# Performance work log

Measured on AMD Instinct MI355X. Metric: run time of the kernel, lower is better.

## Reference

```python
import jax, jax.numpy as jnp
from jax import lax
import numpy as np

D_MODEL = 1024
BATCH = 32
SEQ = 256
DEPTH = 2
DEC_BATCH = 8
DEC_SEQ = 4096
PAST_LEN = 512

GRID_W = 64
D_A = 512
CONV_A = 31
D_B = 512
CONV_B = 3
N_HEADS = 8
HEAD_DIM = 64
D_C = N_HEADS * HEAD_DIM
WIN_ROWS = 8
WIN_COLS = 16
Q_BLOCK_COLS = 16
K_BLOCK_COLS = 32
N_COL_BLOCKS = GRID_W // Q_BLOCK_COLS
D_FF = 2816
N_MOD = 9
N_IN = 2 * D_A + 3 * D_B + 3 * D_C + 3 * D_MODEL
CTX_Q_BLOCK = 128
EPS = 1e-6
NEG_INF = -1e30


def _rms(x, g):
    xf = x.astype(jnp.float32)
    y = xf * lax.rsqrt(jnp.mean(jnp.square(xf), axis=-1, keepdims=True) + EPS)
    return (y * g.astype(jnp.float32)).astype(x.dtype)


def _layer_norm(x, g, b):
    xf = x.astype(jnp.float32)
    mu = jnp.mean(xf, axis=-1, keepdims=True)
    xc = xf - mu
    y = xc * lax.rsqrt(jnp.mean(jnp.square(xc), axis=-1, keepdims=True) + EPS)
    return (y * g.astype(jnp.float32) + b.astype(jnp.float32)).astype(x.dtype)


def _swiglu(u, w_gate, w_up, w_down):
    return (jax.nn.silu(u @ w_gate) * (u @ w_up)) @ w_down


def _modulation(cvec, w_ada, b_ada):
    m = (jax.nn.silu(cvec) @ w_ada + b_ada).reshape(cvec.shape[0], N_MOD, D_MODEL)
    return [m[:, i][:, None, :] for i in range(N_MOD)]


def _dwconv(x, w, b=None):
    k = w.shape[0]
    y = lax.conv_general_dilated(
        x, w[:, None, :].astype(x.dtype), window_strides=(1,),
        padding=[(k // 2, k // 2)], dimension_numbers=('NWC', 'WIO', 'NWC'),
        feature_group_count=x.shape[-1])
    return y if b is None else y + b


def _project(u, w_in):
    sizes = [D_A, D_A, D_B, D_B, D_B, D_C, D_C, D_C, D_MODEL, D_MODEL]
    idx = [int(i) for i in np.cumsum(sizes)]
    return jnp.split(u @ w_in, idx, axis=-1)


def _heads(t):
    return t.reshape(*t.shape[:-1], N_HEADS, HEAD_DIM)


def _context_attention(q, k, v):
    b, t = q.shape[:2]
    scale = HEAD_DIM ** -0.5
    qb = q.reshape(b, t // CTX_Q_BLOCK, CTX_Q_BLOCK, N_HEADS, HEAD_DIM).transpose(1, 0, 2, 3, 4)

    def block(qi):
        s = jnp.einsum('bqhd,bkhd->bhqk', qi, k).astype(jnp.float32) * scale
        p = jax.nn.softmax(s, axis=-1).astype(v.dtype)
        return jnp.einsum('bhqk,bkhd->bqhd', p, v)

    o = lax.map(block, qb)
    return o.transpose(1, 0, 2, 3, 4).reshape(b, t, D_C)


def _neighbourhood_attention(q, k, v, k_ctx, v_ctx, rpb):
    b, t = q.shape[:2]
    rows = t // GRID_W
    kr = min(WIN_ROWS, rows)
    n_loc = kr * K_BLOCK_COLS
    scale = HEAD_DIM ** -0.5
    qg = q.reshape(b, rows, N_COL_BLOCKS, Q_BLOCK_COLS, N_HEADS, HEAD_DIM)
    kg = k.reshape(b, rows, GRID_W, N_HEADS, HEAD_DIM)
    vg = v.reshape(b, rows, GRID_W, N_HEADS, HEAD_DIM)
    q_cols = np.arange(GRID_W).reshape(N_COL_BLOCKS, Q_BLOCK_COLS)
    win_start = np.clip(q_cols - WIN_COLS // 2, 0, GRID_W - WIN_COLS)
    blk_start = np.clip(np.arange(N_COL_BLOCKS) * Q_BLOCK_COLS - WIN_COLS // 2, 0, GRID_W - K_BLOCK_COLS)
    k_cols = blk_start[:, None] + np.arange(K_BLOCK_COLS)
    kc = k_cols[:, None, :]
    col_valid = (kc >= win_start[..., None]) & (kc < win_start[..., None] + WIN_COLS)
    mask = jnp.asarray(np.broadcast_to(col_valid[:, :, None, :],
                                       (N_COL_BLOCKS, Q_BLOCK_COLS, kr, K_BLOCK_COLS))
                       .reshape(N_COL_BLOCKS, Q_BLOCK_COLS, n_loc))
    dc = np.clip(kc - q_cols[..., None], -(WIN_COLS - 1), WIN_COLS - 1) + WIN_COLS - 1
    col_bias = rpb[:, :, dc]

    def row(r):
        rs = jnp.clip(r - kr // 2, 0, rows - kr)
        k_rows = lax.dynamic_slice_in_dim(kg, rs, kr, axis=1)
        v_rows = lax.dynamic_slice_in_dim(vg, rs, kr, axis=1)
        k_loc = jnp.take(k_rows, k_cols, axis=2).transpose(0, 2, 1, 3, 4, 5).reshape(
            b, N_COL_BLOCKS, n_loc, N_HEADS, HEAD_DIM)
        v_loc = jnp.take(v_rows, k_cols, axis=2).transpose(0, 2, 1, 3, 4, 5).reshape(
            b, N_COL_BLOCKS, n_loc, N_HEADS, HEAD_DIM)
        dr = rs + jnp.arange(kr) - r + WIN_ROWS - 1
        bias = jnp.take(col_bias, dr, axis=1).transpose(0, 2, 3, 1, 4).reshape(
            N_HEADS, N_COL_BLOCKS, Q_BLOCK_COLS, n_loc)
        qr = lax.dynamic_index_in_dim(qg, r, axis=1, keepdims=False)
        s_loc = jnp.einsum('bjqhd,bjkhd->bhjqk', qr, k_loc).astype(jnp.float32) * scale \
            + bias.astype(jnp.float32)
        s_loc = jnp.where(mask, s_loc, NEG_INF)
        s_ctx = jnp.einsum('bjqhd,bphd->bhjqp', qr, k_ctx).astype(jnp.float32) * scale
        p = jax.nn.softmax(jnp.concatenate([s_loc, s_ctx], axis=-1), axis=-1).astype(v.dtype)
        o = jnp.einsum('bhjqk,bjkhd->bjqhd', p[..., :n_loc], v_loc) \
            + jnp.einsum('bhjqp,bphd->bjqhd', p[..., n_loc:], v_ctx)
        return o.reshape(b, GRID_W, N_HEADS, HEAD_DIM)

    o = lax.map(row, jnp.arange(rows))
    return o.transpose(1, 0, 2, 3, 4).reshape(b, t, D_C)


def _layer(x, mods, p, ctx_kv):
    sh1, sc1, g1, sh2, sc2, g2, sh3, sc3, g3 = mods
    u = _rms(x, p['g_ff1']) * (1 + sc1) + sh1
    x = x + 0.5 * g1 * _swiglu(u, p['w_ff1_gate'], p['w_ff1_up'], p['w_ff1_down'])

    u = _rms(x, p['g_mix']) * (1 + sc2) + sh2
    a_val, a_gate, b_g, c_g, h_b, q, k, v, ga, gb, gc = _project(u, p['w_in'])
    ha = _dwconv(a_val * jax.nn.sigmoid(a_gate), p['conv_a_w'], p['conv_a_b'])
    ya = jax.nn.silu(_layer_norm(ha, p['ln_a_g'], p['ln_a_b'])) @ p['w_a_out']
    yb = (b_g * _dwconv(c_g * h_b, p['conv_b_w'])) @ p['w_b_out']
    q = _rms(_heads(q), p['q_norm_g'])
    k = _rms(_heads(k), p['k_norm_g'])
    v = _heads(v)
    if ctx_kv is None:
        o = _context_attention(q, k, v)
        new_kv = (k, v)
    else:
        o = _neighbourhood_attention(q, k, v, ctx_kv[0], ctx_kv[1], p['rpb'])
        new_kv = None
    yc = o @ p['w_c_out']
    m = jax.nn.sigmoid(ga) * ya + jax.nn.sigmoid(gb) * yb + jax.nn.sigmoid(gc) * yc
    x = x + g2 * (m @ p['w_merge'])

    u = _rms(x, p['g_ff2']) * (1 + sc3) + sh3
    x = x + 0.5 * g3 * _swiglu(u, p['w_ff2_gate'], p['w_ff2_up'], p['w_ff2_down'])
    return x, new_kv


def setup_inputs(seed: int = 0) -> dict:
    key = jax.random.key(seed)
    ks = jax.random.split(key, 32)
    f32 = jnp.float32

    def nrm(k, shape, scale):
        return jax.random.normal(k, shape, f32) * scale

    L, D = DEPTH, D_MODEL
    return {
        "x_prompt": nrm(ks[0], (BATCH, SEQ, D), 1.0),
        "x_sample": nrm(ks[1], (DEC_BATCH, DEC_SEQ, D), 1.0),
        "cache_k": nrm(ks[2], (DEC_BATCH, DEPTH, PAST_LEN, N_HEADS, HEAD_DIM), 1.0),
        "cache_v": nrm(ks[3], (DEC_BATCH, DEPTH, PAST_LEN, N_HEADS, HEAD_DIM), 1.0),
        "c": nrm(ks[4], (DEC_BATCH, D), 1.0),
        "c_ctx": nrm(ks[5], (D,), 1.0),
        "w_ada": nrm(ks[6], (L, D, N_MOD * D), 0.5 * D ** -0.5),
        "b_ada": nrm(ks[7], (L, N_MOD * D), 0.02),
        "g_ff1": 1.0 + nrm(ks[8], (L, D), 0.02),
        "w_ff1_gate": nrm(ks[9], (L, D, D_FF), D ** -0.5),
        "w_ff1_up": nrm(ks[10], (L, D, D_FF), D ** -0.5),
        "w_ff1_down": nrm(ks[11], (L, D_FF, D), D_FF ** -0.5),
        "g_mix": 1.0 + nrm(ks[12], (L, D), 0.02),
        "w_in": nrm(ks[13], (L, D, N_IN), D ** -0.5),
        "conv_a_w": nrm(ks[14], (L, CONV_A, D_A), CONV_A ** -0.5),
        "conv_a_b": nrm(ks[15], (L, D_A), 0.02),
        "ln_a_g": 1.0 + nrm(ks[16], (L, D_A), 0.02),
        "ln_a_b": nrm(ks[17], (L, D_A), 0.02),
        "w_a_out": nrm(ks[18], (L, D_A, D), D_A ** -0.5),
        "conv_b_w": nrm(ks[19], (L, CONV_B, D_B), CONV_B ** -0.5),
        "w_b_out": nrm(ks[20], (L, D_B, D), D_B ** -0.5),
        "q_norm_g": 1.0 + nrm(ks[21], (L, HEAD_DIM), 0.02),
        "k_norm_g": 1.0 + nrm(ks[22], (L, HEAD_DIM), 0.02),
        "rpb": nrm(ks[23], (L, N_HEADS, 2 * WIN_ROWS - 1, 2 * WIN_COLS - 1), 0.1),
        "w_c_out": nrm(ks[24], (L, D_C, D), D_C ** -0.5),
        "w_merge": nrm(ks[25], (L, D, D), D ** -0.5),
        "g_ff2": 1.0 + nrm(ks[26], (L, D), 0.02),
        "w_ff2_gate": nrm(ks[27], (L, D, D_FF), D ** -0.5),
        "w_ff2_up": nrm(ks[28], (L, D, D_FF), D ** -0.5),
        "w_ff2_down": nrm(ks[29], (L, D_FF, D), D_FF ** -0.5),
    }


def reference(x_prompt, x_sample, cache_k, cache_v, c, c_ctx, w_ada, b_ada,
              g_ff1, w_ff1_gate, w_ff1_up, w_ff1_down, g_mix, w_in,
              conv_a_w, conv_a_b, ln_a_g, ln_a_b, w_a_out, conv_b_w, w_b_out,
              q_norm_g, k_norm_g, rpb, w_c_out, w_merge,
              g_ff2, w_ff2_gate, w_ff2_up, w_ff2_down):
    h_ctx = x_prompt
    h_lat = x_sample
    new_ks = []
    new_vs = []
    for l in range(DEPTH):
        p = {
            'g_ff1': g_ff1[l], 'w_ff1_gate': w_ff1_gate[l], 'w_ff1_up': w_ff1_up[l],
            'w_ff1_down': w_ff1_down[l], 'g_mix': g_mix[l], 'w_in': w_in[l],
            'conv_a_w': conv_a_w[l], 'conv_a_b': conv_a_b[l], 'ln_a_g': ln_a_g[l],
            'ln_a_b': ln_a_b[l], 'w_a_out': w_a_out[l], 'conv_b_w': conv_b_w[l],
            'w_b_out': w_b_out[l], 'q_norm_g': q_norm_g[l], 'k_norm_g': k_norm_g[l],
            'rpb': rpb[l], 'w_c_out': w_c_out[l], 'w_merge': w_merge[l],
            'g_ff2': g_ff2[l], 'w_ff2_gate': w_ff2_gate[l], 'w_ff2_up': w_ff2_up[l],
            'w_ff2_down': w_ff2_down[l],
        }
        mods_ctx = _modulation(c_ctx[None, :], w_ada[l], b_ada[l])
        mods_lat = _modulation(c, w_ada[l], b_ada[l])
        h_ctx, kv = _layer(h_ctx, mods_ctx, p, None)
        new_ks.append(kv[0])
        new_vs.append(kv[1])
        h_lat, _ = _layer(h_lat, mods_lat, p, (cache_k[:, l], cache_v[:, l]))
    new_k = jnp.stack(new_ks, axis=1)
    new_v = jnp.stack(new_vs, axis=1)
    return (h_ctx, h_lat, new_k, new_v)
```

## Files before the change

kernel.hip:

```cpp
#include <hip/hip_runtime.h>
#include <hip/hip_cooperative_groups.h>
#include <cstdio>
#include <cstdint>
namespace cg = cooperative_groups;

#define LAS __attribute__((address_space(3)))
typedef unsigned short bf16_t;
typedef short bf16x8 __attribute__((ext_vector_type(8)));
typedef short s16x4 __attribute__((ext_vector_type(4)));
typedef float f32x4 __attribute__((ext_vector_type(4)));
typedef unsigned u32x4 __attribute__((ext_vector_type(4)));
typedef unsigned u32x2 __attribute__((ext_vector_type(2)));

constexpr int DM = 1024, NCTX = 8192, NLAT = 32768, MTOK = NCTX + NLAT;
constexpr int DFF = 2816, NIN = 7168, NMODV = 9, MODW = 9 * 1024;
constexpr int NWAVES = 8, NTHR = 512;
constexpr float EPS = 1e-6f;

constexpr size_t MiB = 1u << 20;
constexpr size_t WS_MODS = 1 * MiB;
constexpr size_t WS_W = 2 * MiB;
constexpr size_t W_GU1 = WS_W, W_D1 = W_GU1 + 11 * MiB, W_IN = W_D1 + 11 * MiB / 2, W_B = W_IN + 14 * MiB, W_C = W_B + MiB, W_A = W_C + MiB,
                 W_M = W_A + MiB, W_GU2 = W_M + 2 * MiB, W_D2 = W_GU2 + 11 * MiB;
constexpr size_t WS_U = 54 * MiB, WS_H = 134 * MiB;
// ... 204 lines not shown
#pragma unroll
            for (int m = 0; m < 4; ++m) {
                const size_t off = (size_t)(u.pm * BM + ai * HALF + wr * 64 + m * 16 + fr) * DM + col0;
#pragma unroll
                for (int bj = 0; bj < 2; ++bj)
#pragma unroll
                    for (int n = 0; n < 2; ++n) x[m][bj][n] = *(const f32x4*)(in + off + bj * HALF + n * 16);
            }
            __builtin_amdgcn_sched_barrier(0);
#pragma unroll
            for (int m = 0; m < 4; ++m) {
                const size_t off = (size_t)(u.pm * BM + ai * HALF + wr * 64 + m * 16 + fr) * DM + col0;
#pragma unroll
                for (int bj = 0; bj < 2; ++bj)
#pragma unroll
                    for (int n = 0; n < 2; ++n) *(f32x4*)(out + off + bj * HALF + n * 16) = x[m][bj][n] + g[bj][n] * acc[ai][bj][m][n];
            }
            __builtin_amdgcn_sched_barrier(0);
        }
    }
};

struct EpiWin {
    static constexpr bool PERM = true;
    bf16_t *GLU, *CH, *BG, *Q, *Kb, *Vb; const float *qg, *kg; float *newk, *newv; int layer;
    __device__ __forceinline__ void operator()(const Acc& acc, const Unit& u, int wr, int wc, int fr, int fq) const {
        const int row0 = u.pm * BM + wr * 64 + fr, cw = wc * 32 + 8 * fq, pn = u.pn;
        if (pn < 8) {
            bf16_t* O = (pn < 4 ? GLU : CH); const int col0 = (pn & 3) * HALF + cw;
#pragma unroll
            for (int ai = 0; ai < 2; ++ai)
#pragma unroll
                for (int m = 0; m < 4; ++m) {
                    f32x4 h0, h1;
                    if (pn < 4) {
#pragma unroll
                        for (int j = 0; j < 4; ++j) { h0[j] = acc[ai][0][m][0][j] * sigmoidf_(acc[ai][1][m][0][j]); h1[j] = acc[ai][0][m][1][j] * sigmoidf_(acc[ai][1][m][1][j]); }
                    } else { h0 = acc[ai][0][m][0] * acc[ai][1][m][0]; h1 = acc[ai][0][m][1] * acc[ai][1][m][1]; }
                    *(u32x4*)(O + (size_t)(row0 + ai * HALF + m * 16) * 512 + col0) = pack8(h0, h1);
                    __builtin_amdgcn_sched_barrier(0);
                }
        } else if (pn < 10 || pn >= 14) {
            bf16_t* O = (pn < 10 ? BG : Vb); const int colt = (pn < 10 ? pn - 8 : pn - 14) * BM + cw;
            const bool wnew = (pn >= 14) && (u.pm < 32);
#pragma unroll
            for (int ai = 0; ai < 2; ++ai)
#pragma unroll
                for (int m = 0; m < 4; ++m) {
                    const int row = row0 + ai * HALF + m * 16;
#pragma unroll
                    for (int bj = 0; bj < 2; ++bj) {
                        *(u32x4*)(O + (size_t)row * 512 + colt + bj * HALF) = pack8(acc[ai][bj][m][0], acc[ai][bj][m][1]);
                        if (wnew) { float* p = newv + ((size_t)(u.pm * 2 + layer) * 256 + (row - u.pm * BM)) * 512 + colt + bj * HALF;
                            *(f32x4*)p = acc[ai][bj][m][0]; *(f32x4*)(p + 4) = acc[ai][bj][m][1]; }
                    }
                    __builtin_amdgcn_sched_barrier(0);
                }
        } else {
            const bool isk = pn >= 12; bf16_t* O = isk ? Kb : Q; const float* gn = isk ? kg : qg;
            const int head = 4 * ((pn - 10) & 1) + wc; const bool wnew = isk && (u.pm < 32);
            f32x4 gv[2][2];
#pragma unroll
            for (int bj = 0; bj < 2; ++bj)
#pragma unroll
                for (int n = 0; n < 2; ++n) gv[bj][n] = *(const f32x4*)(gn + 32 * bj + 8 * fq + 4 * n);
#pragma unroll
            for (int ai = 0; ai < 2; ++ai)
#pragma unroll
                for (int m = 0; m < 4; ++m) {
                    const int row = row0 + ai * HALF + m * 16;
                    float ss = 0.f;
#pragma unroll
                    for (int bj = 0; bj < 2; ++bj)
#pragma unroll
                        for (int n = 0; n < 2; ++n) { const f32x4 x = acc[ai][bj][m][n]; ss += (x[0] * x[0] + x[1] * x[1]) + (x[2] * x[2] + x[3] * x[3]); }
                    ss += __shfl_xor(ss, 16); ss += __shfl_xor(ss, 32);
                    const float rinv = __builtin_amdgcn_rsqf(ss * (1.f / 64.f) + EPS);
#pragma unroll
                    for (int bj = 0; bj < 2; ++bj) {
                        const f32x4 y0 = acc[ai][bj][m][0] * rinv * gv[bj][0], y1 = acc[ai][bj][m][1] * rinv * gv[bj][1];
                        const int col = head * 64 + 32 * bj + 8 * fq;
                        *(u32x4*)(O + (size_t)row * 512 + col) = pack8(y0, y1);
                        if (wnew) { float* p = newk + ((size_t)(u.pm * 2 + layer) * 256 + (row - u.pm * BM)) * 512 + col; *(f32x4*)p = y0; *(f32x4*)(p + 4) = y1; }
                    }
                    __builtin_amdgcn_sched_barrier(0);
                }
        }
    }
};

struct EpiGates {
    static constexpr bool PERM = true;
    bf16_t* GS;
    __device__ __forceinline__ void operator()(const Acc& acc, const Unit& u, int wr, int wc, int fr, int fq) const {
        const int gi = u.pn >> 2; const int bi = gi == 0 ? 2 : gi - 1; bf16_t* O = GS + (size_t)bi * GS_STRIDE;
        const int row0 = u.pm * BM + wr * 64 + fr, col0 = (u.pn & 3) * BM + wc * 32 + 8 * fq;
#pragma unroll
        for (int ai = 0; ai < 2; ++ai)
#pragma unroll
            for (int m = 0; m < 4; ++m)
#pragma unroll
                for (int bj = 0; bj < 2; ++bj) {
                    f32x4 h0, h1;
#pragma unroll
                    for (int j = 0; j < 4; ++j) { h0[j] = sigmoidf_(acc[ai][bj][m][0][j]); h1[j] = sigmoidf_(acc[ai][bj][m][1][j]); }
                    *(u32x4*)(O + (size_t)(row0 + ai * HALF + m * 16) * DM + col0 + bj * HALF) = pack8(h0, h1);
                    __builtin_amdgcn_sched_barrier(0);
                }
    }
};

struct EpiM {
    static constexpr bool PERM = true;
    const bf16_t* GS; bf16_t* Mo;
    __device__ __forceinline__ void operator()(const Acc& acc, const Unit& u, int wr, int wc, int fr, int fq) const {
        const bf16_t* Gs = GS + (size_t)u.seg * GS_STRIDE;
        const int row0 = u.pm * BM + wr * 64 + fr, col0 = u.pn * BM + wc * 32 + 8 * fq;
#pragma unroll
        for (int ai = 0; ai < 2; ++ai) {
            u32x4 gw[4][2], mw[4][2];
#pragma unroll
            for (int m = 0; m < 4; ++m)
#pragma unroll
                for (int bj = 0; bj < 2; ++bj) {
                    const size_t off = (size_t)(row0 + ai * HALF + m * 16) * DM + col0 + bj * HALF;
                    gw[m][bj] = *(const u32x4*)(Gs + off);
                    mw[m][bj] = (u32x4){0u, 0u, 0u, 0u};
                    if (u.seg != 0) mw[m][bj] = *(const u32x4*)(Mo + off);
                }
            __builtin_amdgcn_sched_barrier(0);
#pragma unroll
            for (int m = 0; m < 4; ++m)
#pragma unroll
                for (int bj = 0; bj < 2; ++bj) {
                    const size_t off = (size_t)(row0 + ai * HALF + m * 16) * DM + col0 + bj * HALF;
                    const u32x4 g4 = gw[m][bj], m4 = mw[m][bj];
                    f32x4 h0, h1;
                    h0[0] = bflo(g4.x) * acc[ai][bj][m][0][0] + bflo(m4.x); h0[1] = bfhi(g4.x) * acc[ai][bj][m][0][1] + bfhi(m4.x);
                    h0[2] = bflo(g4.y) * acc[ai][bj][m][0][2] + bflo(m4.y); h0[3] = bfhi(g4.y) * acc[ai][bj][m][0][3] + bfhi(m4.y);
                    h1[0] = bflo(g4.z) * acc[ai][bj][m][1][0] + bflo(m4.z); h1[1] = bfhi(g4.z) * acc[ai][bj][m][1][1] + bfhi(m4.z);
                    h1[2] = bflo(g4.w) * acc[ai][bj][m][1][2] + bflo(m4.w); h1[3] = bfhi(g4.w) * acc[ai][bj][m][1][3] + bfhi(m4.w);
                    *(u32x4*)(Mo + off) = pack8(h0, h1);
                }
            __builtin_amdgcn_sched_barrier(0);
        }
    }
};
}

struct Args { const float* in[32]; };
__device__ __forceinline__ const float* inp(const Args& a, int i) { return a.in[i + opaque_zero()]; }

__device__ __forceinline__ void cvt_block(const float* W, int N, int K, int k0, int n0, bf16_t* WT, int dst_row0, float* scr, int lane) {
#pragma unroll 8
    for (int i = 0; i < 32; ++i) { const int kk = 2 * i + (lane >> 5); scr[kk * 33 + (lane & 31)] = W[(size_t)(k0 + kk) * N + n0 + (lane & 31)]; }
    LDS_WAIT();
    const int c = lane & 7;
#pragma unroll
    for (int j = 0; j < 4; ++j) { const int n = (lane >> 3) + 8 * j; const float* s = scr + (8 * c) * 33 + n;
        u32x4 o; o.x = pk2(s[0 * 33], s[1 * 33]); o.y = pk2(s[2 * 33], s[3 * 33]); o.z = pk2(s[4 * 33], s[5 * 33]); o.w = pk2(s[6 * 33], s[7 * 33]);
        *(u32x4*)(WT + (size_t)(dst_row0 + n) * K + k0 + 8 * c) = o; }
    LDS_WAIT();
}
__device__ __forceinline__ int win_dst(int n) {
    if (n < 512) return 256 * (n >> 7) + (n & 127);
    if (n < 1024) { const int s = n - 512; return 256 * (s >> 7) + 128 + (s & 127); }
    if (n < 1536) return 2048 + (n - 1024);
    if (n < 2048) { const int s = n - 1536; return 1024 + 256 * (s >> 7) + (s & 127); }
    if (n < 2560) { const int s = n - 2048; return 1024 + 256 * (s >> 7) + 128 + (s & 127); }
    if (n < 3584) { const int base = n < 3072 ? 2560 : 3072; const int s = n - base, head = s >> 6, dim = s & 63;
        return base + 256 * (head >> 2) + 128 * (dim >> 5) + 32 * (head & 3) + (dim & 31); }
    return n;
}
__device__ __forceinline__ void convert_weights(const Args& a, int l, unsigned char* lds, int gw, int ngw, int wave, int lane) {
    float* scr = (float*)(lds + wave * 8448);
    unsigned char* ws = (unsigned char*)inp(a, 31);
    constexpr int I_GU = 16 * 88, I_D = 44 * 32, I_IN = 16 * 224, I_O = 8 * 32, I_M = 16 * 32;
    constexpr int NIT = 6 * I_GU + I_IN + 3 * I_O + I_M;
    static_assert(I_GU == I_D, "");
    for (int it = gw; it < NIT; it += ngw) {
        int r = it;
        if (r < 6 * I_GU) {
            const int which = r / I_GU; r -= which * I_GU;
            const int ff = which / 3, kind = which % 3;
            if (kind < 2) {
                const float* W = inp(a, (ff ? 27 : 9) + kind) + (size_t)l * DM * DFF;
                const int kb = r / 88, nb = r % 88, n0 = nb * 32;
                cvt_block(W, DFF, DM, kb * 64, n0, (bf16_t*)(ws + (ff ? W_GU2 : W_GU1)), 256 * (n0 >> 7) + 128 * kind + (n0 & 127), scr, lane);
            } else {
                const float* W = inp(a, ff ? 29 : 11) + (size_t)l * DFF * DM;
                const int kb = r / 32, nb = r % 32;
                cvt_block(W, DM, DFF, kb * 64, nb * 32, (bf16_t*)(ws + (ff ? W_D2 : W_D1)), nb * 32, scr, lane);
            }
            continue;
        }
        r -= 6 * I_GU;
        if (r < I_IN) { const int kb = r / 224, nb = r % 224; cvt_block(inp(a, 13) + (size_t)l * DM * NIN, NIN, DM, kb * 64, nb * 32, (bf16_t*)(ws + W_IN), win_dst(nb * 32), scr, lane); continue; }
        r -= I_IN;
        if (r < 3 * I_O) { const int which = r / I_O; r -= which * I_O; const int kb = r / 32, nb = r % 32;
            const float* W = inp(a, which == 0 ? 18 : (which == 1 ? 20 : 24)) + (size_t)l * 512 * DM;
            cvt_block(W, DM, 512, kb * 64, nb * 32, (bf16_t*)(ws + (which == 0 ? W_A : (which == 1 ? W_B : W_C))), nb * 32, scr, lane); continue; }
        r -= 3 * I_O;
        { const int kb = r / 32, nb = r % 32; cvt_block(inp(a, 25) + (size_t)l * DM * DM, DM, DM, kb * 64, nb * 32, (bf16_t*)(ws + W_M), nb * 32, scr, lane); }
    }
}

__device__ __forceinline__ void compute_mods(const Args& a, unsigned char* lds, int tid, int wave, int lane) {
    float* sT = (float*)lds;
    float* red = (float*)(lds + 49152);
    const float* c = inp(a, 4); const float* cctx = inp(a, 5);
    for (int k = tid; k < DM; k += NTHR) {
        sT[k * 12 + 0] = siluf_(cctx[k]);
#pragma unroll
        for (int v = 1; v < 9; ++v) sT[k * 12 + v] = siluf_(c[(v - 1) * DM + k]);
        sT[k * 12 + 9] = 0.f; sT[k * 12 + 10] = 0.f; sT[k * 12 + 11] = 0.f;
    }
    __syncthreads();
    float* mods = (float*)((unsigned char*)inp(a, 31) + WS_MODS);
    for (int unit = blockIdx.x; unit < 288; unit += gridDim.x) {
        const int l = unit / 144, cb = unit % 144, col = cb * 64 + lane;
        const float* W = inp(a, 6) + (size_t)l * DM * MODW + col;
        float acc[9];
#pragma unroll
        for (int v = 0; v < 9; ++v) acc[v] = 0.f;
#pragma unroll 8
        for (int kk = 0; kk < 128; ++kk) {
            const int k = wave * 128 + kk;
            const float w = W[(size_t)k * MODW];
            const f32x4 s0 = *(const f32x4*)(sT + k * 12), s1 = *(const f32x4*)(sT + k * 12 + 4), s2 = *(const f32x4*)(sT + k * 12 + 8);
            acc[0] += s0[0] * w; acc[1] += s0[1] * w; acc[2] += s0[2] * w; acc[3] += s0[3] * w;
            acc[4] += s1[0] * w; acc[5] += s1[1] * w; acc[6] += s1[2] * w; acc[7] += s1[3] * w; acc[8] += s2[0] * w;
        }
#pragma unroll
        for (int v = 0; v < 9; ++v) red[(wave * 9 + v) * 64 + lane] = acc[v];
        __syncthreads();
        for (int idx = tid; idx < 576; idx += NTHR) {
            const int v = idx >> 6, ln = idx & 63; float s = inp(a, 7)[(size_t)l * MODW + cb * 64 + ln];
#pragma unroll
            for (int w = 0; w < 8; ++w) s += red[(w * 9 + v) * 64 + ln];
            mods[((size_t)l * 9 + v) * MODW + cb * 64 + ln] = s;
        }
        __syncthreads();
    }
}

__device__ __forceinline__ void adaln_phase(const float* in0, const float* in1, const float* g, const float* modl, int ish, bf16_t* U, int gw, int ngw, int lane) {
    static_assert(MTOK % (2 * 256 * NWAVES) == 0, "row pairs");
    for (int row0 = gw; row0 < MTOK; row0 += 2 * ngw) {
        f32x4 x[2][4];
#pragma unroll
        for (int h = 0; h < 2; ++h) { const int row = min(row0 + h * ngw, MTOK - 1); const float* xr = (row < NCTX ? in0 : in1) + (size_t)row * DM;
#pragma unroll
            for (int j = 0; j < 4; ++j) x[h][j] = *(const f32x4*)(xr + 256 * j + 4 * lane); }
#pragma unroll
        for (int h = 0; h < 2; ++h) {
            const int row = row0 + h * ngw; if (row >= MTOK) break;
            const int v = row < NCTX ? 0 : 1 + ((row - NCTX) >> 12);
            const float* sh = modl + (size_t)v * MODW + ish * DM; const float* sc = sh + DM;
            float ss = 0.f;
#pragma unroll
            for (int j = 0; j < 4; ++j) ss += (x[h][j][0] * x[h][j][0] + x[h][j][1] * x[h][j][1]) + (x[h][j][2] * x[h][j][2] + x[h][j][3] * x[h][j][3]);
            const float rinv = __builtin_amdgcn_rsqf(wave_sum(ss) * (1.f / DM) + EPS);
#pragma unroll
            for (int j = 0; j < 4; ++j) {
                const int c = 256 * j + 4 * lane;
                const f32x4 gg = *(const f32x4*)(g + c), s1 = *(const f32x4*)(sc + c), s0 = *(const f32x4*)(sh + c);
                const f32x4 y = x[h][j] * rinv * gg * (s1 + 1.f) + s0;
                u32x2 w; w.x = pk2(y[0], y[1]); w.y = pk2(y[2], y[3]);
                *(u32x2*)(U + (size_t)row * DM + c) = w;
            }
        }
    }
}

namespace att {
constexpr int TK = 128, PITCH = 272, KS_OFF = 0, VS_OFF = TK * PITCH, RPB_OFF = 2 * TK * PITCH;
typedef short v4i16_t __attribute__((ext_vector_type(4)));
__device__ __forceinline__ s16x4 vtr(const LAS char* p) { return __builtin_bit_cast(s16x4, __builtin_amdgcn_ds_read_tr16_b64_v4i16((LAS v4i16_t*)p)); }

struct TileSrc { const bf16_t* k; const bf16_t* v; };

template <bool LOCAL>
__device__ __forceinline__ void tile_compute(const LAS char* ldsb, const bf16x8 (&qf)[2], f32x4 (&O)[4], float& mrun, float& lrun,
                                             int hl, int koff, int fr, int fq, int lane, const float* rpbrow, const int (&dci)[8], unsigned vmask) {
    constexpr int NMT = LOCAL ? 4 : 8;
#define ATT_KEYOFF(mt) (LOCAL ? (((mt) >> 1) * 64 + koff + 16 * ((mt) & 1)) : 16 * (mt))
    f32x4 s[NMT];
#pragma unroll
    for (int mt = 0; mt < NMT; ++mt) {
        s[mt] = (f32x4){0.f, 0.f, 0.f, 0.f};
#pragma unroll
        for (int ks = 0; ks < 2; ++ks) {
            const bf16x8 kf = *(const LAS bf16x8*)(ldsb + KS_OFF + (ATT_KEYOFF(mt) + fr) * PITCH + hl * 128 + ks * 64 + fq * 16);
            s[mt] = __builtin_amdgcn_mfma_f32_16x16x32_bf16(kf, qf[ks], s[mt], 0, 0, 0);
        }
    }
    constexpr float C1 = 0.125f * 1.4426950408889634f;
    float tmax = -1e30f;
    if (LOCAL) {
#pragma unroll
        for (int mt = 0; mt < NMT; ++mt)
#pragma unroll
            for (int j = 0; j < 4; ++j) {
                float v = __builtin_fmaf(s[mt][j], C1, rpbrow[(mt >> 1) * 32 + dci[(mt & 1) * 4 + j]]);
                if (!((vmask >> ((mt & 1) * 4 + j)) & 1u)) v = -1e30f;
                s[mt][j] = v; tmax = fmaxf(tmax, v);
            }
    } else {
#pragma unroll
        for (int mt = 0; mt < NMT; ++mt)
#pragma unroll
            for (int j = 0; j < 4; ++j) tmax = fmaxf(tmax, s[mt][j]);
        tmax *= C1;
    }
    tmax = fmaxf(tmax, __shfl_xor(tmax, 16)); tmax = fmaxf(tmax, __shfl_xor(tmax, 32));
    const float mnew = fmaxf(mrun, tmax), alpha = __builtin_amdgcn_exp2f(mrun - mnew);
    float psum = 0.f;
#pragma unroll
    for (int mt = 0; mt < NMT; ++mt)
#pragma unroll
        for (int j = 0; j < 4; ++j) { const float p = __builtin_amdgcn_exp2f(LOCAL ? s[mt][j] - mnew : __builtin_fmaf(s[mt][j], C1, -mnew)); s[mt][j] = p; psum += p; }
    lrun = lrun * alpha + psum; mrun = mnew;
#pragma unroll
    for (int dt = 0; dt < 4; ++dt) O[dt] = O[dt] * alpha;
    const int g = lane >> 4, q = (lane & 15) >> 2, p4 = lane & 3;
#pragma unroll
    for (int kk = 0; kk < NMT / 2; ++kk) {
        bf16x8 pb;
        { const u32x4 w = pg8::pack8(s[2 * kk], s[2 * kk + 1]); pb = __builtin_bit_cast(bf16x8, w); }
#pragma unroll
        for (int dt = 0; dt < 4; ++dt) {
            const LAS char* vb = ldsb + VS_OFF + hl * 128 + 32 * dt + 8 * p4;
            const s16x4 v0 = vtr(vb + (ATT_KEYOFF(2 * kk) + 4 * g + q) * PITCH);
            const s16x4 v1 = vtr(vb + (ATT_KEYOFF(2 * kk + 1) + 4 * g + q) * PITCH);
            bf16x8 vf; vf[0] = v0[0]; vf[1] = v0[1]; vf[2] = v0[2]; vf[3] = v0[3]; vf[4] = v1[0]; vf[5] = v1[1]; vf[6] = v1[2]; vf[7] = v1[3];
            O[dt] = __builtin_amdgcn_mfma_f32_16x16x32_bf16(vf, pb, O[dt], 0, 0, 0);
        }
    }
#undef ATT_KEYOFF
}

template <bool LATENT>
__device__ __forceinline__ void unit(unsigned char* lds, bf16_t* QO, const bf16_t* Kb, const bf16_t* Vb, const bf16_t* CK, const bf16_t* CV, const float* rpb_l,
                                     int qrow0  , int keyrow0  , int hp, int r  ,
                                     int tid, int wave, int lane) {
    const LAS char* ldsb = (const LAS char*)(LAS unsigned char*)lds;
    const int hl = wave >> 2, J = wave & 3, fr = lane & 15, fq = lane >> 4;
    const int rs = LATENT ? min(max(r - 4, 0), 56) : 0;
    constexpr int NT = LATENT ? 8 : 2;
    int dci[8]; unsigned vmask = 0u; int koff = 0;
    if (LATENT) {
        const int qc = 16 * J + fr, wstart = min(max(qc - 8, 0), 48);
        koff = min(max(16 * J - 8, 0), 32);
#pragma unroll
        for (int mt = 0; mt < 2; ++mt)
#pragma unroll
            for (int j = 0; j < 4; ++j) { const int kc = koff + 16 * mt + 4 * fq + j;
                dci[mt * 4 + j] = min(max(kc - qc, -15), 15) + 15;
                if (kc >= wstart && kc < wstart + 16) vmask |= 1u << (mt * 4 + j); }
        float* tb = (float*)(lds + RPB_OFF);
        for (int i = tid; i < 2 * 15 * 32; i += NTHR) { const int h2 = i / 480, rem = i % 480, dr = rem >> 5, dc = rem & 31;
            tb[i] = dc < 31 ? rpb_l[((2 * hp + h2) * 15 + dr) * 31 + dc] * 1.4426950408889634f : 0.f; }
    } else {
#pragma unroll
        for (int i = 0; i < 8; ++i) dci[i] = 0;
    }
    bf16x8 qf[2];
    { const bf16_t* qp = QO + (size_t)(qrow0 + 16 * J + fr) * 512 + (2 * hp + hl) * 64 + 8 * fq;
      qf[0] = *(const bf16x8*)qp; qf[1] = *(const bf16x8*)(qp + 32); }
    f32x4 O[4];
#pragma unroll
    for (int dt = 0; dt < 4; ++dt) O[dt] = (f32x4){0.f, 0.f, 0.f, 0.f};
    float mrun = -1e30f, lrun = 0.f;
    const int key0 = tid >> 4, part = tid & 15;
    u32x4 kA[4], vA[4], kB[4], vB[4];
    auto tsrc = [&](int t) -> TileSrc {
        TileSrc s;
        if (LATENT) {
            if (t < 4) { s.k = CK + (size_t)(t * TK) * 512 + hp * 128; s.v = CV + (size_t)(t * TK) * 512 + hp * 128; }
            else { const size_t ro = (size_t)(keyrow0 + (rs + 2 * (t - 4)) * 64) * 512 + hp * 128; s.k = Kb + ro; s.v = Vb + ro; }
        } else { const size_t ro = (size_t)(keyrow0 + t * TK) * 512 + hp * 128; s.k = Kb + ro; s.v = Vb + ro; }
        return s;
    };
#define ATT_GLOAD(KR, VR, t) do { const TileSrc s_ = tsrc(t); _Pragma("unroll") for (int i = 0; i < 4; ++i) { const size_t o = (size_t)(key0 + 32 * i) * 512 + part * 8; \
        KR[i] = *(const u32x4*)(s_.k + o); VR[i] = *(const u32x4*)(s_.v + o); } } while (0)
#define ATT_BAR() do { asm volatile("s_waitcnt lgkmcnt(0)" ::: "memory"); __builtin_amdgcn_s_barrier(); asm volatile("" ::: "memory"); } while (0)
#define ATT_LSTORE(KR, VR) do { _Pragma("unroll") for (int i = 0; i < 4; ++i) { const int lo = (key0 + 32 * i) * PITCH + part * 16; \
        *(u32x4*)(lds + KS_OFF + lo) = KR[i]; *(u32x4*)(lds + VS_OFF + lo) = VR[i]; } } while (0)
#define ATT_COMPUTE(t) do { if (LATENT && (t) >= 4) { const int dr = (rs + 2 * ((t) - 4)) - r + 7; \
            const float* rpbrow = (const float*)(lds + RPB_OFF) + (hl * 15 + dr) * 32; \
            tile_compute<true>(ldsb, qf, O, mrun, lrun, hl, koff, fr, fq, lane, rpbrow, dci, vmask); \
        } else { tile_compute<false>(ldsb, qf, O, mrun, lrun, hl, 0, fr, fq, lane, nullptr, dci, 0u); } } while (0)
    ATT_GLOAD(kA, vA, 0); ATT_GLOAD(kB, vB, 1);
    for (int t = 0; t < NT; t += 2) {
        ATT_BAR();
        ATT_LSTORE(kA, vA);
        ATT_BAR();
        if (t + 2 < NT) ATT_GLOAD(kA, vA, t + 2);
        ATT_COMPUTE(t);
        ATT_BAR();
        ATT_LSTORE(kB, vB);
        ATT_BAR();
        if (t + 3 < NT) ATT_GLOAD(kB, vB, t + 3);
        ATT_COMPUTE(t + 1);
    }
#undef ATT_GLOAD
#undef ATT_BAR
#undef ATT_LSTORE
#undef ATT_COMPUTE
    lrun += __shfl_xor(lrun, 16); lrun += __shfl_xor(lrun, 32);
    const float linv = 1.f / lrun;
    bf16_t* op = QO + (size_t)(qrow0 + 16 * J + fr) * 512 + (2 * hp + hl) * 64 + 4 * fq;
#pragma unroll
    for (int dt = 0; dt < 4; ++dt) { u32x2 w; w.x = cvt_pk_bf16(O[dt][0] * linv, O[dt][1] * linv); w.y = cvt_pk_bf16(O[dt][2] * linv, O[dt][3] * linv); *(u32x2*)(op + 16 * dt) = w; }
    __syncthreads();
}
}

__device__ __forceinline__ void conva_unit(unsigned char* lds, const bf16_t* GLU, bf16_t* AOUT, const float* cw, const float* cb, const float* lg, const float* lb,
                                           int rowbase, int len, int t0, int tid, int wave, int lane) {
    bf16_t* in_s = (bf16_t*)lds;
    float* hs = (float*)(lds + 62 * 512 * 2);
    for (int idx = tid; idx < 62 * 64; idx += NTHR) {
        const int i = idx >> 6, ch = idx & 63, p = t0 - 15 + i;
        u32x4 v = (u32x4){0u, 0u, 0u, 0u};
        if (p >= 0 && p < len) v = *(const u32x4*)(GLU + (size_t)(rowbase + p) * 512 + ch * 8);
        *(u32x4*)(in_s + i * 512 + ch * 8) = v;
    }
    float w[31];
#pragma unroll
    for (int j = 0; j < 31; ++j) w[j] = cw[j * 512 + tid];
    const float bias = cb[tid];
    __syncthreads();
    float col[62];
#pragma unroll
    for (int i = 0; i < 62; ++i) col[i] = __uint_as_float((unsigned)in_s[i * 512 + tid] << 16);
#pragma unroll
    for (int tt = 0; tt < 32; ++tt) {
        float acc = bias;
#pragma unroll
        for (int j = 0; j < 31; ++j) acc += col[tt + j] * w[j];
        hs[tt * 512 + tid] = acc;
    }
    __syncthreads();
#pragma unroll
    for (int q = 0; q < 4; ++q) {
        const int tt = wave * 4 + q;
        const f32x4 a = *(const f32x4*)(hs + tt * 512 + lane * 8), b = *(const f32x4*)(hs + tt * 512 + lane * 8 + 4);
        const float mean = wave_sum((a[0] + a[1]) + (a[2] + a[3]) + (b[0] + b[1]) + (b[2] + b[3])) * (1.f / 512.f);
        const f32x4 da = a - mean, db = b - mean;
        const float var = wave_sum((da[0] * da[0] + da[1] * da[1]) + (da[2] * da[2] + da[3] * da[3]) + (db[0] * db[0] + db[1] * db[1]) + (db[2] * db[2] + db[3] * db[3])) * (1.f / 512.f);
        const float rstd = __builtin_amdgcn_rsqf(var + EPS);
        const f32x4 g0 = *(const f32x4*)(lg + lane * 8), g1 = *(const f32x4*)(lg + lane * 8 + 4), b0 = *(const f32x4*)(lb + lane * 8), b1 = *(const f32x4*)(lb + lane * 8 + 4);
        f32x4 y0 = da * rstd * g0 + b0, y1 = db * rstd * g1 + b1;
#pragma unroll
        for (int j = 0; j < 4; ++j) { y0[j] = siluf_(y0[j]); y1[j] = siluf_(y1[j]); }
        *(u32x4*)(AOUT + (size_t)(rowbase + t0 + tt) * 512 + lane * 8) = pg8::pack8(y0, y1);
    }
    __syncthreads();
}

__device__ __forceinline__ void convb_phase(bf16_t* BG, const bf16_t* CH, const float* w3, int gtid, int nthreads) {
    for (int idx = gtid; idx < MTOK * 64; idx += nthreads) {
        const int row = idx >> 6, ch = idx & 63;
        int pos, len; if (row < NCTX) { pos = row & 255; len = 256; } else { pos = (row - NCTX) & 4095; len = 4096; }
        const u32x4 z = (u32x4){0u, 0u, 0u, 0u};
        const u32x4 c1 = *(const u32x4*)(CH + (size_t)row * 512 + ch * 8);
        const u32x4 c0 = pos > 0 ? *(const u32x4*)(CH + (size_t)(row - 1) * 512 + ch * 8) : z;
        const u32x4 c2 = pos < len - 1 ? *(const u32x4*)(CH + (size_t)(row + 1) * 512 + ch * 8) : z;
        const u32x4 bg = *(const u32x4*)(BG + (size_t)row * 512 + ch * 8);
        f32x4 wa[3], wb[3];
#pragma unroll
        for (int j = 0; j < 3; ++j) { wa[j] = *(const f32x4*)(w3 + j * 512 + ch * 8); wb[j] = *(const f32x4*)(w3 + j * 512 + ch * 8 + 4); }
        f32x4 y0, y1;
#define CB_(o, k, W, c0w, c1w, c2w, bgw, F) o[k] = F(bgw) * (F(c0w) * W[0][k] + F(c1w) * W[1][k] + F(c2w) * W[2][k])
        CB_(y0, 0, wa, c0.x, c1.x, c2.x, bg.x, bflo); CB_(y0, 1, wa, c0.x, c1.x, c2.x, bg.x, bfhi);
        CB_(y0, 2, wa, c0.y, c1.y, c2.y, bg.y, bflo); CB_(y0, 3, wa, c0.y, c1.y, c2.y, bg.y, bfhi);
        CB_(y1, 0, wb, c0.z, c1.z, c2.z, bg.z, bflo); CB_(y1, 1, wb, c0.z, c1.z, c2.z, bg.z, bfhi);
        CB_(y1, 2, wb, c0.w, c1.w, c2.w, bg.w, bflo); CB_(y1, 3, wb, c0.w, c1.w, c2.w, bg.w, bfhi);
#undef CB_
        *(u32x4*)(BG + (size_t)row * 512 + ch * 8) = pg8::pack8(y0, y1);
    }
}

#define XB_TMO      128
#define XB_XCNT(j)  (256  + 64 * (j))
#define XB_XSUB(j)  (1280 + 64 * (j))
#define XB_XGEN(j)  (2304 + 64 * (j))
#define XB_TOP      3328
#define XB_TOPGEN   3392
#define XCD_BAR_WORDS 3456
#define XB_SPIN_CAP (1u << 18)

__device__ __forceinline__ unsigned xb_ld(unsigned* p)              { return __hip_atomic_load(p, __ATOMIC_RELAXED, __HIP_MEMORY_SCOPE_AGENT); }
__device__ __forceinline__ unsigned xb_add(unsigned* p, unsigned v) { return __hip_atomic_fetch_add(p, v, __ATOMIC_RELAXED, __HIP_MEMORY_SCOPE_AGENT); }
__device__ __forceinline__ unsigned xb_xcc_id() { return (unsigned)__builtin_amdgcn_s_getreg((3 << 11) | 20) & 0xFu; }
#define XB_SPIN(cond, bar) do { unsigned _sp = 0; while (cond) { __builtin_amdgcn_s_sleep(1); \
    if ((++_sp & 255u) == 0u) { if (xb_ld(&(bar)[XB_TMO])) break; if (_sp > XB_SPIN_CAP) { atomicAdd(&(bar)[XB_TMO], 1u); break; } } } } while (0)

struct XcdBarrier {
    unsigned* bar; unsigned x;
    volatile LAS unsigned* st;
};

__device__ __forceinline__ XcdBarrier xcd_barrier_post(unsigned* bar, volatile LAS unsigned* st) {
    XcdBarrier b; b.bar = bar; b.x = xb_xcc_id(); b.st = st;
    if (threadIdx.x == 0) (void)xb_add(&bar[XB_XCNT(b.x)], 1u);
    return b;
}
__device__ __forceinline__ void xcd_barrier_complete(unsigned* bar, unsigned x, unsigned& nloc, unsigned& nx) {
    const unsigned G = gridDim.x * gridDim.y * gridDim.z;
    unsigned sum, cnt, mine, sp = 0u;
    for (;;) {
        sum = 0u; cnt = 0u; mine = 0u;
#pragma unroll
        for (unsigned j = 0; j < 16; ++j) { const unsigned c = xb_ld(&bar[XB_XCNT(j)]); sum += c; cnt += (c > 0u) ? 1u : 0u; mine = (j == x) ? c : mine; }
        if (sum == G) break;
        __builtin_amdgcn_s_sleep(1);
        if ((++sp & 255u) == 0u) { if (xb_ld(&bar[XB_TMO])) break; if (sp > XB_SPIN_CAP) { atomicAdd(&bar[XB_TMO], 1u); break; } }
    }
    nloc = mine > 0u ? mine : 1u; nx = cnt > 0u ? cnt : 1u;
}

__device__ __forceinline__ void xcd_barrier(const XcdBarrier& b) {
    asm volatile("s_waitcnt vmcnt(0)" ::: "memory");
    __syncthreads();
    if (threadIdx.x == 0) {
        unsigned* bar = b.bar;
        __builtin_amdgcn_s_waitcnt(0);
        unsigned nloc = b.st[0], nx = b.st[1];
        if (nloc == 0u) { xcd_barrier_complete(bar, b.x, nloc, nx); b.st[0] = nloc; b.st[1] = nx; }
        const unsigned old = xb_add(&bar[XB_XSUB(b.x)], 1u);
        const unsigned gen = old / nloc;
        if (old + 1u == (gen + 1u) * nloc) {
            __builtin_amdgcn_fence(__ATOMIC_RELEASE, "agent");
            asm volatile("s_waitcnt vmcnt(0)" ::: "memory");
            const unsigned og = xb_add(&bar[XB_TOP], 1u);
            const unsigned tg = og / nx;
            if (og + 1u == (tg + 1u) * nx) xb_add(&bar[XB_TOPGEN], 1u);
            else XB_SPIN(xb_ld(&bar[XB_TOPGEN]) == tg, bar);
            __builtin_amdgcn_fence(__ATOMIC_ACQUIRE, "agent");
            xb_add(&bar[XB_XGEN(b.x)], 1u);
            asm volatile("s_waitcnt vmcnt(0)" ::: "memory");
        } else {
            XB_SPIN(xb_ld(&bar[XB_XGEN(b.x)]) == gen, bar);
            __builtin_amdgcn_fence(__ATOMIC_ACQUIRE, "agent");
            asm volatile("s_waitcnt vmcnt(0)" ::: "memory");
        }
    }
    __syncthreads();
}


#ifndef PHASE_MASK
#define PHASE_MASK 0xFFFFF
#endif
#define PH_ON(n) ((PHASE_MASK >> (n)) & 1)
#ifndef LAST_PHASE
#define LAST_PHASE 99
#endif
#define PHX(n) if (l * 12 + (n) <= LAST_PHASE)

__global__ void __launch_bounds__(NTHR, 2) fwd_megakernel(Args a) {
    extern __shared__ __attribute__((aligned(16))) unsigned char lds[];
    cg::grid_group grid = cg::this_grid();
    const int G = gridDim.x, bx = blockIdx.x;
    PG8_LAS unsigned char* ldsg = (PG8_LAS unsigned char*)lds;
    grid.sync();
    volatile LAS unsigned* bst = (volatile LAS unsigned*)((LAS unsigned char*)lds + LDS_BYTES - 64);
    if (threadIdx.x < 16) bst[threadIdx.x] = 0u;
    __syncthreads();
    (void)xcd_barrier_post((unsigned*)inp(a, 31), bst);
#define GSYNC() do { XcdBarrier b_; b_.bar = (unsigned*)inp(a, 31); b_.x = xb_xcc_id(); b_.st = (volatile LAS unsigned*)((LAS unsigned char*)lds + LDS_BYTES - 64); xcd_barrier(b_); } while (0)
#define TIDS const int tid = threadIdx.x + opaque_vzero(), lane = tid & 63, wave = __builtin_amdgcn_readfirstlane(tid >> 6); \
             const int gw = bx * NWAVES + wave, ngw = G * NWAVES, gtid = bx * NTHR + tid, nthreads = G * NTHR; (void)gw; (void)ngw; (void)gtid; (void)nthreads; (void)lane;
#define BASES const int z_ = opaque_zero(); unsigned char* ws = (unsigned char*)inp(a, 31); float* out = (float*)inp(a, 30); const int lp = l + z_; const int bxp = bx + z_, Gp = G + z_; (void)bxp; (void)Gp; \
              const float* modl = (const float*)(ws + WS_MODS) + (size_t)lp * 9 * MODW; (void)modl; (void)out;

    {
        TIDS
#if PH_ON(0)
        compute_mods(a, lds, tid, wave, lane);
#endif
        unsigned char* ws = (unsigned char*)inp(a, 31);
        bf16_t* CK = (bf16_t*)(ws + WS_CK); bf16_t* CV = (bf16_t*)(ws + WS_CV);
        for (int i = gtid; i < 2 * 524288; i += nthreads) {
            const int which = i >= 524288; const int j = which ? i - 524288 : i;
            const float* src = inp(a, which ? 3 : 2) + (size_t)j * 8; bf16_t* dst = (which ? CV : CK) + (size_t)j * 8;
            const f32x4 x0 = *(const f32x4*)src, x1 = *(const f32x4*)(src + 4);
            u32x4 w; w.x = pk2(x0[0], x0[1]); w.y = pk2(x0[2], x0[3]); w.z = pk2(x1[0], x1[1]); w.w = pk2(x1[2], x1[3]);
            *(u32x4*)dst = w;
        }
    }
    GSYNC();

    for (int l = 0; l < 2; ++l) {
        PHX(1) {
            TIDS BASES
#if PH_ON(1)
            convert_weights(a, lp, lds, gw, ngw, wave, lane);
#endif
#if PH_ON(2)
            const float* xin0 = lp == 0 ? inp(a, 0) : out;
            const float* xin1 = lp == 0 ? inp(a, 1) - (size_t)NCTX * DM : out;
            adaln_phase(xin0, xin1, inp(a, 8) + lp * DM, modl, 0, (bf16_t*)(ws + WS_U), gw, ngw, lane);
#endif
        }
        GSYNC();
#if PH_ON(3)
        PHX(2) { BASES
          pg8::Gemm g{(const bf16_t*)(ws + WS_U), (const bf16_t*)(ws + W_GU1), 0, 0, MTOK, 2 * DFF, DM}; pg8::Order S; S.init(MTOK, 2 * DFF, Gp, bxp, 1);
          pg8::EpiSwiGLU E{(bf16_t*)(ws + WS_H)}; pg8::gemm_phase<pg8::EpiSwiGLU, true, true>(ldsg, g, S, E); }
#endif
        GSYNC();
#if PH_ON(4)
        PHX(3) { BASES
          const float* xin0 = lp == 0 ? inp(a, 0) : out;
          const float* xin1 = lp == 0 ? inp(a, 1) - (size_t)NCTX * DM : out;
          pg8::Gemm g{(const bf16_t*)(ws + WS_H), (const bf16_t*)(ws + W_D1), 0, 0, MTOK, DM, DFF}; pg8::Order S; S.init(MTOK, DM, Gp, bxp, 1);
          pg8::EpiResid E{xin0, xin1, out, modl + 2 * DM, 0.5f}; pg8::gemm_phase<pg8::EpiResid, true, true>(ldsg, g, S, E); }
#endif
        GSYNC();
#if PH_ON(14)
        PHX(4) { TIDS BASES
          adaln_phase(out, out, inp(a, 12) + lp * DM, modl, 3, (bf16_t*)(ws + WS_U), gw, ngw, lane); }
#endif
        GSYNC();
#if PH_ON(5)
        PHX(5) { BASES
          float* newk = out + (size_t)MTOK * DM; float* newv = newk + (size_t)32 * 2 * 256 * 512;
          pg8::Gemm g{(const bf16_t*)(ws + WS_U), (const bf16_t*)(ws + W_IN), 0, 0, MTOK, 4096, DM}; pg8::Order S; S.init(MTOK, 4096, Gp, bxp, 1);
          pg8::EpiWin E{(bf16_t*)(ws + WS_GLU), (bf16_t*)(ws + WS_CH), (bf16_t*)(ws + WS_BG), (bf16_t*)(ws + WS_Q), (bf16_t*)(ws + WS_K), (bf16_t*)(ws + WS_V),
                        inp(a, 21) + lp * 64, inp(a, 22) + lp * 64, newk, newv, lp};
          pg8::gemm_phase<pg8::EpiWin, true, true>(ldsg, g, S, E); }
// ... 99 lines not shown
```

Baseline: 5.624 ms.

## Vectorize weight conversion, split attention into dual online-softmax streams, pair rows in convB

Weight-conversion staging now reads float4 vectors instead of scalar loads. The modulation GEMV inner loop is unrolled further. Attention tile computation is split into two independent online-softmax accumulators over key halves, merged at the end, to expose more instruction-level parallelism. ConvB processes two rows per thread to reuse neighbouring C loads. This costs extra registers (a second accumulator set) and risks lower occupancy.

```diff
diff --git a/kernel.hip b/kernel.hip
--- a/kernel.hip
+++ b/kernel.hip
@@ -380,8 +380,12 @@
 __device__ __forceinline__ const float* inp(const Args& a, int i) { return a.in[i + opaque_zero()]; }
 
 __device__ __forceinline__ void cvt_block(const float* W, int N, int K, int k0, int n0, bf16_t* WT, int dst_row0, float* scr, int lane) {
-#pragma unroll 8
-    for (int i = 0; i < 32; ++i) { const int kk = 2 * i + (lane >> 5); scr[kk * 33 + (lane & 31)] = W[(size_t)(k0 + kk) * N + n0 + (lane & 31)]; }
+    const int kq = lane >> 3, n4 = (lane & 7) * 4;
+    f32x4 v[8];
+#pragma unroll
+    for (int i = 0; i < 8; ++i) v[i] = *(const f32x4*)(W + (size_t)(k0 + kq + 8 * i) * N + n0 + n4);
+#pragma unroll
+    for (int i = 0; i < 8; ++i) { float* d = scr + (kq + 8 * i) * 33 + n4; d[0] = v[i][0]; d[1] = v[i][1]; d[2] = v[i][2]; d[3] = v[i][3]; }
     LDS_WAIT();
     const int c = lane & 7;
 #pragma unroll
@@ -451,7 +455,7 @@
         float acc[9];
 #pragma unroll
         for (int v = 0; v < 9; ++v) acc[v] = 0.f;
-#pragma unroll 8
+#pragma unroll 32
         for (int kk = 0; kk < 128; ++kk) {
             const int k = wave * 128 + kk;
             const float w = W[(size_t)k * MODW];
@@ -510,9 +514,9 @@
 
 template <bool LOCAL>
 __device__ __forceinline__ void tile_compute(const LAS char* ldsb, const bf16x8 (&qf)[2], f32x4 (&O)[4], float& mrun, float& lrun,
-                                             int hl, int koff, int fr, int fq, int lane, const float* rpbrow, const int (&dci)[8], unsigned vmask) {
-    constexpr int NMT = LOCAL ? 4 : 8;
-#define ATT_KEYOFF(mt) (LOCAL ? (((mt) >> 1) * 64 + koff + 16 * ((mt) & 1)) : 16 * (mt))
+                                             int hl, int kbase, int koff, int fr, int fq, int lane, const float* rpbrow, const int (&dci)[8], unsigned vmask) {
+    constexpr int NMT = LOCAL ? 2 : 4;
+#define ATT_KEYOFF(mt) (kbase + (LOCAL ? koff : 0) + 16 * (mt))
     f32x4 s[NMT];
 #pragma unroll
     for (int mt = 0; mt < NMT; ++mt) {
@@ -530,8 +534,8 @@
         for (int mt = 0; mt < NMT; ++mt)
 #pragma unroll
             for (int j = 0; j < 4; ++j) {
-                float v = __builtin_fmaf(s[mt][j], C1, rpbrow[(mt >> 1) * 32 + dci[(mt & 1) * 4 + j]]);
-                if (!((vmask >> ((mt & 1) * 4 + j)) & 1u)) v = -1e30f;
+                float v = __builtin_fmaf(s[mt][j], C1, rpbrow[dci[mt * 4 + j]]);
+                if (!((vmask >> (mt * 4 + j)) & 1u)) v = -1e30f;
                 s[mt][j] = v; tmax = fmaxf(tmax, v);
             }
     } else {
@@ -596,10 +600,10 @@
     bf16x8 qf[2];
     { const bf16_t* qp = QO + (size_t)(qrow0 + 16 * J + fr) * 512 + (2 * hp + hl) * 64 + 8 * fq;
       qf[0] = *(const bf16x8*)qp; qf[1] = *(const bf16x8*)(qp + 32); }
-    f32x4 O[4];
-#pragma unroll
-    for (int dt = 0; dt < 4; ++dt) O[dt] = (f32x4){0.f, 0.f, 0.f, 0.f};
-    float mrun = -1e30f, lrun = 0.f;
+    f32x4 O[4], OB[4];
+#pragma unroll
+    for (int dt = 0; dt < 4; ++dt) { O[dt] = (f32x4){0.f, 0.f, 0.f, 0.f}; OB[dt] = (f32x4){0.f, 0.f, 0.f, 0.f}; }
+    float mrun = -1e30f, lrun = 0.f, mrunB = -1e30f, lrunB = 0.f;
     const int key0 = tid >> 4, part = tid & 15;
     u32x4 kA[4], vA[4], kB[4], vB[4];
     auto tsrc = [&](int t) -> TileSrc {
@@ -617,8 +621,10 @@
         *(u32x4*)(lds + KS_OFF + lo) = KR[i]; *(u32x4*)(lds + VS_OFF + lo) = VR[i]; } } while (0)
 #define ATT_COMPUTE(t) do { if (LATENT && (t) >= 4) { const int dr = (rs + 2 * ((t) - 4)) - r + 7; \
             const float* rpbrow = (const float*)(lds + RPB_OFF) + (hl * 15 + dr) * 32; \
-            tile_compute<true>(ldsb, qf, O, mrun, lrun, hl, koff, fr, fq, lane, rpbrow, dci, vmask); \
-        } else { tile_compute<false>(ldsb, qf, O, mrun, lrun, hl, 0, fr, fq, lane, nullptr, dci, 0u); } } while (0)
+            tile_compute<true>(ldsb, qf, O, mrun, lrun, hl, 0, koff, fr, fq, lane, rpbrow, dci, vmask); \
+            tile_compute<true>(ldsb, qf, OB, mrunB, lrunB, hl, 64, koff, fr, fq, lane, rpbrow + 32, dci, vmask); \
+        } else { tile_compute<false>(ldsb, qf, O, mrun, lrun, hl, 0, 0, fr, fq, lane, nullptr, dci, 0u); \
+                 tile_compute<false>(ldsb, qf, OB, mrunB, lrunB, hl, 64, 0, fr, fq, lane, nullptr, dci, 0u); } } while (0)
     ATT_GLOAD(kA, vA, 0); ATT_GLOAD(kB, vB, 1);
     for (int t = 0; t < NT; t += 2) {
         ATT_BAR();
@@ -636,6 +642,10 @@
 #undef ATT_BAR
 #undef ATT_LSTORE
 #undef ATT_COMPUTE
+    { const float mm = fmaxf(mrun, mrunB), aA = __builtin_amdgcn_exp2f(mrun - mm), aB = __builtin_amdgcn_exp2f(mrunB - mm);
+      lrun = lrun * aA + lrunB * aB;
+#pragma unroll
+      for (int dt = 0; dt < 4; ++dt) O[dt] = O[dt] * aA + OB[dt] * aB; }
     lrun += __shfl_xor(lrun, 16); lrun += __shfl_xor(lrun, 32);
     const float linv = 1.f / lrun;
     bf16_t* op = QO + (size_t)(qrow0 + 16 * J + fr) * 512 + (2 * hp + hl) * 64 + 4 * fq;
@@ -688,26 +698,24 @@
     __syncthreads();
 }
 
+__device__ __forceinline__ f32x4 cb_lo(u32x4 v) { return (f32x4){bflo(v.x), bfhi(v.x), bflo(v.y), bfhi(v.y)}; }
+__device__ __forceinline__ f32x4 cb_hi(u32x4 v) { return (f32x4){bflo(v.z), bfhi(v.z), bflo(v.w), bfhi(v.w)}; }
 __device__ __forceinline__ void convb_phase(bf16_t* BG, const bf16_t* CH, const float* w3, int gtid, int nthreads) {
-    for (int idx = gtid; idx < MTOK * 64; idx += nthreads) {
-        const int row = idx >> 6, ch = idx & 63;
+    const u32x4 z = (u32x4){0u, 0u, 0u, 0u};
+    for (int idx = gtid; idx < (MTOK / 2) * 64; idx += nthreads) {
+        const int row = (idx >> 6) * 2, ch = idx & 63;
         int pos, len; if (row < NCTX) { pos = row & 255; len = 256; } else { pos = (row - NCTX) & 4095; len = 4096; }
-        const u32x4 z = (u32x4){0u, 0u, 0u, 0u};
-        const u32x4 c1 = *(const u32x4*)(CH + (size_t)row * 512 + ch * 8);
-        const u32x4 c0 = pos > 0 ? *(const u32x4*)(CH + (size_t)(row - 1) * 512 + ch * 8) : z;
-        const u32x4 c2 = pos < len - 1 ? *(const u32x4*)(CH + (size_t)(row + 1) * 512 + ch * 8) : z;
-        const u32x4 bg = *(const u32x4*)(BG + (size_t)row * 512 + ch * 8);
+        const bf16_t* cp = CH + (size_t)row * 512 + ch * 8; bf16_t* bp = BG + (size_t)row * 512 + ch * 8;
+        const u32x4 c1 = *(const u32x4*)cp, c2 = *(const u32x4*)(cp + 512);
+        const u32x4 c0 = pos > 0 ? *(const u32x4*)(cp - 512) : z;
+        const u32x4 c3 = pos + 2 < len ? *(const u32x4*)(cp + 1024) : z;
+        const u32x4 b0 = *(const u32x4*)bp, b1 = *(const u32x4*)(bp + 512);
         f32x4 wa[3], wb[3];
 #pragma unroll
         for (int j = 0; j < 3; ++j) { wa[j] = *(const f32x4*)(w3 + j * 512 + ch * 8); wb[j] = *(const f32x4*)(w3 + j * 512 + ch * 8 + 4); }
-        f32x4 y0, y1;
-#define CB_(o, k, W, c0w, c1w, c2w, bgw, F) o[k] = F(bgw) * (F(c0w) * W[0][k] + F(c1w) * W[1][k] + F(c2w) * W[2][k])
-        CB_(y0, 0, wa, c0.x, c1.x, c2.x, bg.x, bflo); CB_(y0, 1, wa, c0.x, c1.x, c2.x, bg.x, bfhi);
-        CB_(y0, 2, wa, c0.y, c1.y, c2.y, bg.y, bflo); CB_(y0, 3, wa, c0.y, c1.y, c2.y, bg.y, bfhi);
-        CB_(y1, 0, wb, c0.z, c1.z, c2.z, bg.z, bflo); CB_(y1, 1, wb, c0.z, c1.z, c2.z, bg.z, bfhi);
-        CB_(y1, 2, wb, c0.w, c1.w, c2.w, bg.w, bflo); CB_(y1, 3, wb, c0.w, c1.w, c2.w, bg.w, bfhi);
-#undef CB_
-        *(u32x4*)(BG + (size_t)row * 512 + ch * 8) = pg8::pack8(y0, y1);
+        const f32x4 y0a = cb_lo(b0) * (cb_lo(c0) * wa[0] + cb_lo(c1) * wa[1] + cb_lo(c2) * wa[2]), y0b = cb_hi(b0) * (cb_hi(c0) * wb[0] + cb_hi(c1) * wb[1] + cb_hi(c2) * wb[2]);
+        const f32x4 y1a = cb_lo(b1) * (cb_lo(c1) * wa[0] + cb_lo(c2) * wa[1] + cb_lo(c3) * wa[2]), y1b = cb_hi(b1) * (cb_hi(c1) * wb[0] + cb_hi(c2) * wb[1] + cb_hi(c3) * wb[2]);
+        *(u32x4*)bp = pg8::pack8(y0a, y0b); *(u32x4*)(bp + 512) = pg8::pack8(y1a, y1b);
     }
 }
 
```

New measurement: 5.610 ms. Within noise of the previous version (-0.2%).
